# Optimization experiments

Hardware: AMD Instinct MI355X
Metric: run time of the kernel (lower is better)

The kernel has to match this reference:

```python
import math
import jax, jax.numpy as jnp
from jax import lax

D_MODEL = 1024
BATCH = 4
SEQ = 4096
DEPTH = 4

GRID_W = 64
CTX_LEN = 256
N_MIXERS = 3
D_FF = 4 * D_MODEL
EPS = 1e-6
ROPE_THETA = 10000.0

MLA_HEADS = 8
MLA_NOPE = 128
MLA_ROPE = 64
MLA_V = 128
MLA_Q_LORA = 384
MLA_KV_LORA = 256
MLA_SCALE = 1.0 / math.sqrt(MLA_NOPE + MLA_ROPE)
Q_BLOCK = 128

S5_GROUP = 16
S5_GROUPS = D_MODEL // S5_GROUP
S5_STATE = 64
S5_DT_MIN = 1e-3
S5_DT_MAX = 1e-1

LRU_WIDTH = 5 * D_MODEL // 4
LRU_BLOCKS = 10
LRU_BW = LRU_WIDTH // LRU_BLOCKS
LRU_C = 8.0
CONV_W = 4
CONV_LEFT = 1

N_A = (DEPTH + 2) // 3
N_B = (DEPTH + 1) // 3
N_C = DEPTH // 3


def rmsnorm(x, g):
    xf = x.astype(jnp.float32)
    inv = lax.rsqrt(jnp.mean(xf * xf, axis=-1, keepdims=True) + EPS)
    return (xf * inv * g.astype(jnp.float32)).astype(x.dtype)


def modulate(x, shift, scale):
    return x * (1 + scale) + shift


def sq_relu_mlp(h, w1, w2):
    return jnp.square(jax.nn.relu(h @ w1)) @ w2


def axial_rope_tables(n_tokens):
    rows = n_tokens // GRID_W
    row = jnp.repeat(jnp.arange(rows, dtype=jnp.float32), GRID_W)
    col = jnp.tile(jnp.arange(GRID_W, dtype=jnp.float32), rows)
    n_freq = MLA_ROPE // 4
    freqs = ROPE_THETA ** (-jnp.arange(n_freq, dtype=jnp.float32) / n_freq)
    ang_r = row[:, None] * freqs[None, :]
    ang_c = col[:, None] * freqs[None, :]
    ang = jnp.concatenate([ang_r, ang_r, ang_c, ang_c], axis=-1)
    return jnp.cos(ang), jnp.sin(ang)


def apply_axial_rope(x, cos, sin):
    x1, x2, x3, x4 = jnp.split(x, 4, axis=-1)
    rot = jnp.concatenate([-x2, x1, -x4, x3], axis=-1)
    return x * cos + rot * sin


def mla_queries(h, w_dq, g_q, w_uq, g_qk):
    bsz, n, _ = h.shape
    q = (rmsnorm(h @ w_dq, g_q) @ w_uq).reshape(bsz, n, MLA_HEADS, MLA_NOPE + MLA_ROPE)
    q_nope = rmsnorm(q[..., :MLA_NOPE], g_qk[0, :MLA_NOPE])
    q_rope = rmsnorm(q[..., MLA_NOPE:], g_qk[0, MLA_NOPE:])
    return q_nope, q_rope


def mla_keys(h, w_dkv, g_kv, w_ukv, g_qk):
    bsz, n, _ = h.shape
    kv = h @ w_dkv
    c_kv = rmsnorm(kv[..., :MLA_KV_LORA], g_kv)
    k_rope = rmsnorm(kv[..., MLA_KV_LORA:], g_qk[1, MLA_NOPE:])
    kvu = (c_kv @ w_ukv).reshape(bsz, n, MLA_HEADS, MLA_NOPE + MLA_V)
    k_nope = rmsnorm(kvu[..., :MLA_NOPE], g_qk[1, :MLA_NOPE])
    v = kvu[..., MLA_NOPE:]
    return k_nope, k_rope, v


def mla_attend(q_nope, q_rope, k_nope, k_rope, v):
    s = (jnp.einsum('bqhd,bkhd->bhqk', q_nope, k_nope)
         + jnp.einsum('bqhr,bkr->bhqk', q_rope, k_rope))
    p = jax.nn.softmax(s.astype(jnp.float32) * MLA_SCALE, axis=-1).astype(v.dtype)
    return jnp.einsum('bhqk,bkhd->bqhd', p, v)


def mla_mixer(h, hc, cos, sin, w_dq, g_q, w_uq, w_dkv, g_kv, w_ukv, g_qk, w_o, need_ctx):
    bsz, n_tok, _ = h.shape
    n_ctx = hc.shape[1]
    qn, qr = mla_queries(h, w_dq, g_q, w_uq, g_qk)
    qr = apply_axial_rope(qr, cos[:, None, :], sin[:, None, :])
    kn, kr, v = mla_keys(h, w_dkv, g_kv, w_ukv, g_qk)
    kr = apply_axial_rope(kr, cos, sin)
    ckn, ckr, cv = mla_keys(hc, w_dkv, g_kv, w_ukv, g_qk)
    kn_all = jnp.concatenate([ckn, kn], axis=1)
    kr_all = jnp.concatenate([ckr, kr], axis=1)
    v_all = jnp.concatenate([cv, v], axis=1)
    n_blk = n_tok // Q_BLOCK

    def to_blocks(t):
        return t.reshape((bsz, n_blk, Q_BLOCK) + t.shape[2:]).swapaxes(0, 1)

    o = lax.map(lambda qs: mla_attend(qs[0], qs[1], kn_all, kr_all, v_all),
                (to_blocks(qn), to_blocks(qr)))
    o = o.swapaxes(0, 1).reshape(bsz, n_tok, MLA_HEADS * MLA_V)
    y = o @ w_o
    yc = None
    if need_ctx:
        cqn, cqr = mla_queries(hc, w_dq, g_q, w_uq, g_qk)
        yc = mla_attend(cqn, cqr, ckn, ckr, cv).reshape(bsz, n_ctx, MLA_HEADS * MLA_V) @ w_o
    return y, yc


def _affine_combine(e1, e2):
    a1, b1 = e1
    a2, b2 = e2
    return a2 * a1, a2 * b1 + b2


def linear_scan(a, b, h0, reverse):
    if h0 is not None:
        edge = b.shape[1] - 1 if reverse else 0
        b = b.at[:, edge].add(a[:, edge] * h0)
    _, h = lax.associative_scan(_affine_combine, (a, b), axis=1, reverse=reverse)
    return h


def s5_discretize(a_re, a_im, log_dt, b_re, b_im):
    lam = lax.complex(a_re.astype(jnp.float32), a_im.astype(jnp.float32))
    dt = jnp.exp(log_dt.astype(jnp.float32))[:, None]
    a_bar = jnp.exp(lam * dt)
    b_mat = lax.complex(b_re.astype(jnp.float32), b_im.astype(jnp.float32))
    b_bar = ((a_bar - 1) / lam)[..., None] * b_mat
    return a_bar, b_bar


def s5_glu(y, w_glu, dtype):
    z = jax.nn.gelu(y).astype(dtype)
    zv, zg = jnp.split(z @ w_glu, 2, axis=-1)
    return zv * jax.nn.sigmoid(zg)


def s5_mixer(h, hc, a_re, a_im, log_dt, b_re, b_im, c_re, c_im, d, w_glu, need_ctx):
    bsz, n_tok, _ = h.shape
    n_ctx = hc.shape[1]
    hf = h.astype(jnp.float32)
    hcf = hc.astype(jnp.float32)
    dd = d.astype(jnp.float32)
    u = hf.reshape(bsz, n_tok, S5_GROUPS, S5_GROUP).astype(jnp.complex64)
    uc = hcf.reshape(bsz, n_ctx, S5_GROUPS, S5_GROUP).astype(jnp.complex64)
    y = hf * dd
    yc = hcf * dd if need_ctx else None
    for direction, reverse in enumerate((False, True)):
        a_bar, b_bar = s5_discretize(a_re[direction], a_im[direction], log_dt[direction],
                                     b_re[direction], b_im[direction])
        c_mat = lax.complex(c_re[direction].astype(jnp.float32), c_im[direction].astype(jnp.float32))
        sc = linear_scan(jnp.broadcast_to(a_bar, (1, n_ctx) + a_bar.shape),
                         jnp.einsum('blgi,gpi->blgp', uc, b_bar), None, reverse)
        s0 = sc[:, 0] if reverse else sc[:, -1]
        s = linear_scan(jnp.broadcast_to(a_bar, (1, n_tok) + a_bar.shape),
                        jnp.einsum('blgi,gpi->blgp', u, b_bar), s0, reverse)
        y = y + jnp.real(jnp.einsum('blgp,gip->blgi', s, c_mat)).reshape(bsz, n_tok, D_MODEL)
        if need_ctx:
            yc = yc + jnp.real(jnp.einsum('blgp,gip->blgi', sc, c_mat)).reshape(bsz, n_ctx, D_MODEL)
    out = s5_glu(y, w_glu, h.dtype)
    out_c = s5_glu(yc, w_glu, h.dtype) if need_ctx else None
    return out, out_c


def depthwise_conv(x, w, b):
    out = lax.conv_general_dilated(x, w[:, None, :], window_strides=(1,),
                                   padding=[(CONV_LEFT, CONV_W - 1 - CONV_LEFT)],
                                   dimension_numbers=('NWC', 'WIO', 'NWC'),
                                   feature_group_count=x.shape[-1])
    return out + b


def rglru_coeffs(x, w_gate, b_gate, lam):
    bsz, n, _ = x.shape
    xf = x.astype(jnp.float32)
    xb = xf.reshape(bsz, n, LRU_BLOCKS, LRU_BW)
    gates = jnp.einsum('blnj,gnjk->gblnk', xb, w_gate.astype(jnp.float32)).reshape(2, bsz, n, LRU_WIDTH)
    gates = gates + b_gate.astype(jnp.float32)[:, None, None, :]
    r = jax.nn.sigmoid(gates[0])
    i_gate = jax.nn.sigmoid(gates[1])
    log_a = -LRU_C * r * jax.nn.softplus(-lam.astype(jnp.float32))
    a = jnp.exp(log_a)
    b = jnp.sqrt(-jnp.expm1(2.0 * log_a)) * (i_gate * xf)
    return a, b


def lru_mixer(h, hc, w_in, conv_w, conv_b, w_gate, b_gate, lam, w_out, need_ctx):
    w_g, w_x = w_in[:, :LRU_WIDTH], w_in[:, LRU_WIDTH:]
    xr = depthwise_conv(h @ w_x, conv_w, conv_b)
    xrc = depthwise_conv(hc @ w_x, conv_w, conv_b)
    hs = None
    hsc = None
    for direction, reverse in enumerate((False, True)):
        ac, bc = rglru_coeffs(xrc, w_gate[direction], b_gate[direction], lam[direction])
        sc = linear_scan(ac, bc, None, reverse)
        s0 = sc[:, 0] if reverse else sc[:, -1]
        a, b = rglru_coeffs(xr, w_gate[direction], b_gate[direction], lam[direction])
        s = linear_scan(a, b, s0, reverse)
        hs = s if hs is None else hs + s
        hsc = sc if hsc is None else hsc + sc
    y = (jax.nn.gelu(h @ w_g) * hs.astype(h.dtype)) @ w_out
    yc = (jax.nn.gelu(hc @ w_g) * hsc.astype(hc.dtype)) @ w_out if need_ctx else None
    return y, yc


def setup_inputs(seed: int = 0) -> dict:
    key = jax.random.key(seed)
    keys = iter(jax.random.split(key, 48))
    f32 = jnp.float32
    D = D_MODEL

    def nrm(shape, scale=1.0):
        return jax.random.normal(next(keys), shape, f32) * scale

    def gain(shape):
        return 1.0 + nrm(shape, 0.02)

    n_idx = jnp.arange(S5_STATE, dtype=f32)
    lru_u = jax.random.uniform(next(keys), (N_C, 2, LRU_WIDTH), f32, 0.9, 0.999)
    lru_a = lru_u ** (1.0 / LRU_C)
    return {
        'x': nrm((BATCH, SEQ, D)),
        'c': nrm((BATCH, D)),
        'ctx': nrm((BATCH, CTX_LEN, D)),
        'c_ctx': nrm((D,)),
        'ada_w': nrm((DEPTH, D, 6 * D), 0.5 * D ** -0.5),
        'ada_b': nrm((DEPTH, 6 * D), 0.01),
        'norm_g': gain((DEPTH, 2, D)),
        'mla_w_dq': nrm((N_A, D, MLA_Q_LORA), D ** -0.5),
        'mla_g_q': gain((N_A, MLA_Q_LORA)),
        'mla_w_uq': nrm((N_A, MLA_Q_LORA, MLA_HEADS * (MLA_NOPE + MLA_ROPE)), MLA_Q_LORA ** -0.5),
        'mla_w_dkv': nrm((N_A, D, MLA_KV_LORA + MLA_ROPE), D ** -0.5),
        'mla_g_kv': gain((N_A, MLA_KV_LORA)),
        'mla_w_ukv': nrm((N_A, MLA_KV_LORA, MLA_HEADS * (MLA_NOPE + MLA_V)), MLA_KV_LORA ** -0.5),
        'mla_g_qk': gain((N_A, 2, MLA_NOPE + MLA_ROPE)),
        'mla_w_o': nrm((N_A, MLA_HEADS * MLA_V, D), (MLA_HEADS * MLA_V) ** -0.5),
        's5_a_re': -0.5 + nrm((N_B, 2, S5_GROUPS, S5_STATE), 0.01),
        's5_a_im': math.pi * n_idx + nrm((N_B, 2, S5_GROUPS, S5_STATE), 0.01),
        's5_log_dt': jax.random.uniform(next(keys), (N_B, 2, S5_GROUPS), f32,
                                        math.log(S5_DT_MIN), math.log(S5_DT_MAX)),
        's5_b_re': nrm((N_B, 2, S5_GROUPS, S5_STATE, S5_GROUP), (2 * S5_GROUP) ** -0.5),
        's5_b_im': nrm((N_B, 2, S5_GROUPS, S5_STATE, S5_GROUP), (2 * S5_GROUP) ** -0.5),
        's5_c_re': nrm((N_B, 2, S5_GROUPS, S5_GROUP, S5_STATE), S5_STATE ** -0.5),
        's5_c_im': nrm((N_B, 2, S5_GROUPS, S5_GROUP, S5_STATE), S5_STATE ** -0.5),
        's5_d': nrm((N_B, D)),
        's5_w_glu': nrm((N_B, D, 2 * D), D ** -0.5),
        'lru_w_in': nrm((N_C, D, 2 * LRU_WIDTH), D ** -0.5),
        'lru_conv_w': nrm((N_C, CONV_W, LRU_WIDTH), CONV_W ** -0.5),
        'lru_conv_b': nrm((N_C, LRU_WIDTH), 0.01),
# ... rest of the reference not shown
```

## Files before the change

### kernel.hip

```cpp
#include <hip/hip_runtime.h>
#include <hip/hip_cooperative_groups.h>
#include <cstdio>
#include <cstdint>
namespace cg = cooperative_groups;

#ifndef NAIVE_GEMM
#define NAIVE_GEMM 0
#endif

#define DI __device__ __forceinline__
#define LAS __attribute__((address_space(3)))
typedef unsigned short bf16_t;
typedef short bf16x8 __attribute__((ext_vector_type(8)));
typedef short s16x4 __attribute__((ext_vector_type(4)));
typedef float f32x4 __attribute__((ext_vector_type(4)));
typedef float f32x2 __attribute__((ext_vector_type(2)));
typedef float f32x16 __attribute__((ext_vector_type(16)));
typedef unsigned u32x4 __attribute__((ext_vector_type(4)));
typedef unsigned u32x2 __attribute__((ext_vector_type(2)));

constexpr int DM = 1024, NB = 4, SEQ = 4096, CTXL = 256, RPB = SEQ + CTXL  , MROWS = NB * RPB  ;
constexpr int NTHREADS = 512, NWAVES = 8;
constexpr int LRUW = 1280;
constexpr float EPS = 1e-6f;
constexpr float QSCALE = 0.07216878364870323f * 1.4426950408889634f;

constexpr size_t MiB = 1u << 20;
constexpr size_t WS_MOD = 1 * MiB;
constexpr size_t WS_ROPE = 1 * MiB + 512 * 1024;
constexpr size_t WS_S5C = 2 * MiB;
constexpr size_t WS_CTXLAT = 4 * MiB;
constexpr size_t WS_WMIX = 8 * MiB;
constexpr size_t WS_WMLP = 19 * MiB;
constexpr size_t WS_H = 35 * MiB;
constexpr size_t WS_T = 69 * MiB;
constexpr size_t WS_END = WS_T + 270 * MiB;
constexpr size_t T_DQKV = 0, T_CQ = 51 * MiB, T_CKV = 64 * MiB, T_KR = 73 * MiB, T_QPRE = 76 * MiB, T_KVPRE = 127 * MiB;
constexpr size_t T_Z = 0, T_S5E = 40 * MiB, T_S5S = 50 * MiB;
constexpr size_t T_GX = 0  , T_LA = 43 * MiB  , T_BB = 129 * MiB, T_XPRE = 43 * MiB  ,
                 T_XR = 215 * MiB, T_GH = 215 * MiB  , T_LP = 258 * MiB, T_LE = 261 * MiB, T_LS = 264 * MiB;
constexpr size_t LRU_DIRSTRIDE = 43 * MiB;
constexpr size_t T_HID = 0;
constexpr size_t T_SLAB_M = 140 * MiB  , T_SLAB_A = 200 * MiB  , T_SLAB_A_LRU = 172 * MiB  ;
constexpr size_t WM_D = 0  , WM_UQ = 1572864  , WM_UKV = WM_UQ + 1179648  , WM_O = WM_UKV + 1048576  ;
constexpr size_t WM_GLU = 0;
constexpr size_t WM_X = 0  , WM_G = 2621440, WM_GATE = 2 * 2621440  , WM_OUT = 3 * 2621440  ;

struct KArgs {
    const float* in[33];
    float* out;
    unsigned char* ws;
};
constexpr int PTAB_OFF = 163072;
struct Params {
    float* out;
    unsigned char* ws;
    const LAS unsigned long long* tab;
};
__device__ __forceinline__ const float* IN(const Params& p, int k) {
    const unsigned long long v = p.tab[k];
    const unsigned lo = __builtin_amdgcn_readfirstlane((unsigned)v), hi = __builtin_amdgcn_readfirstlane((unsigned)(v >> 32));
    return (const float*)(const __attribute__((address_space(1))) float*)(((unsigned long long)hi << 32) | lo);
}

DI float ZF() { float z; asm volatile("v_mov_b32 %0, 0" : "=v"(z)); return z; }
DI int TIDX() { int t = threadIdx.x; asm volatile("" : "+v"(t)); return t; }
DI int BIDX() { int t = blockIdx.x; asm volatile("" : "+s"(t)); return t; }
DI int GDIM() { int t = gridDim.x; asm volatile("" : "+s"(t)); return t; }
typedef __bf16 bf16x2_t __attribute__((ext_vector_type(2)));
DI unsigned pk2(float lo, float hi) { f32x2 v = {lo, hi}; bf16x2_t b = __builtin_convertvector(v, bf16x2_t); return __builtin_bit_cast(unsigned, b); }
DI unsigned f2bf(float f) { return pk2(f, 0.f) & 0xffffu; }
DI float bflo(unsigned w) { return __uint_as_float(w << 16); }
DI float bfhi(unsigned w) { return __uint_as_float(w & 0xffff0000u); }
DI float bf2f(bf16_t h) { return __uint_as_float((unsigned)h << 16); }
DI float wave_sum(float v) {
#pragma unroll
    for (int o = 32; o; o >>= 1) v += __shfl_xor(v, o);
    return v;
}
DI float sigmoidf_(float x) { return __builtin_amdgcn_rcpf(1.f + __builtin_amdgcn_exp2f(-1.4426950408889634f * x)); }
DI float gelu_tanh(float x) {
    const float t = fmaf(x * x, 0.10294324f, 2.3022082f); return x * __builtin_amdgcn_rcpf(1.f + __builtin_amdgcn_exp2f(-x * t));
}
#define LDS_FENCE() asm volatile("s_waitcnt lgkmcnt(0)" ::: "memory")

DI float* lat_row(const Params& p, int row) {
    const int b = row / RPB, rb = row - b * RPB;
    return rb < CTXL ? (float*)(p.ws + WS_CTXLAT) + (size_t)(b * CTXL + rb) * DM : p.out + (size_t)(b * SEQ + rb - CTXL) * DM;
}

DI void mod_phase(const Params& p, char* lds, int ml, int rank, int nr) {
    float* sv = (float*)lds;
    float* red = (float*)(lds + 20480);
    const int tid = TIDX();
    __syncthreads();
    for (int i = tid; i < 5 * 1024; i += NTHREADS) { const int mi = i >> 10, k = i & 1023; const float x = mi < 4 ? IN(p, 1)[mi * 1024 + k] : IN(p, 3)[k]; sv[i] = x / (1.f + __expf(-x)); }
    __syncthreads();
    float* modv = (float*)(p.ws + WS_MOD);
    for (int grp = rank; grp < 256; grp += nr) {
        const int ks = tid / 6, cq = tid - ks * 6;
        if (ks < 64) {
            const float* w = IN(p, 4) + (size_t)ml * 1024 * 6144 + (size_t)(ks * 16) * 6144 + grp * 24 + cq * 4;
            f32x4 a0 = {0, 0, 0, 0}, a1 = a0, a2 = a0, a3 = a0, a4 = a0;
            f32x4 wv[16];
#pragma unroll
            for (int u = 0; u < 16; ++u) wv[u] = *(const f32x4*)(w + (size_t)u * 6144);
#pragma unroll
            for (int u = 0; u < 16; ++u) { const int k = ks * 16 + u; a0 += sv[k] * wv[u]; a1 += sv[1024 + k] * wv[u]; a2 += sv[2048 + k] * wv[u]; a3 += sv[3072 + k] * wv[u]; a4 += sv[4096 + k] * wv[u]; }
            f32x4* r = (f32x4*)red + (ks * 6 + cq) * 5;
            r[0] = a0; r[1] = a1; r[2] = a2; r[3] = a3; r[4] = a4;
        }
        __syncthreads();
        if (tid < 480) {
            const int o = tid >> 4, part = tid & 15, q = o / 5, mi = o - q * 5;
            f32x4 s = {0, 0, 0, 0};
#pragma unroll
            for (int k2 = 0; k2 < 4; ++k2) s += ((const f32x4*)red)[((part * 4 + k2) * 6 + q) * 5 + mi];
#pragma unroll
            for (int d = 1; d < 16; d <<= 1) { s[0] += __shfl_xor(s[0], d); s[1] += __shfl_xor(s[1], d); s[2] += __shfl_xor(s[2], d); s[3] += __shfl_xor(s[3], d); }
            if (part == 0) { const int cc = grp * 24 + q * 4; *(f32x4*)(modv + (size_t)(mi * 4 + ml) * 6144 + cc) = s + *(const f32x4*)(IN(p, 5) + ml * 6144 + cc); }
        }
        __syncthreads();
    }
}

struct PrepCtx { char* ldsw; int gw, nw, lane, tcount; };
DI void prep_T(PrepCtx& c, const float* src, int lds_, int K, int N, bf16_t* dst, int ldd, int zero_delta = 0, int hi_stride = 32, const float* kscale = nullptr) {
    const int ntn = N / 64, nt = (K / 64) * ntn;
    unsigned* T = (unsigned*)c.ldsw;
    const int lane = c.lane, c4 = (lane & 15) * 4, r = lane >> 4, rr = lane >> 3, kc = lane & 7;
    int first = (c.gw - c.tcount) % c.nw; if (first < 0) first += c.nw;
    for (int t = first; t < nt; t += c.nw) {
        const int kt = t / ntn, nn = t - kt * ntn;
        const float* s = src + (size_t)(kt * 64 + 2 * r) * lds_ + nn * 64 + c4;
        f32x4 v0[8], v1[8];
#pragma unroll
        for (int i = 0; i < 8; ++i) { v0[i] = *(const f32x4*)(s + (size_t)(8 * i) * lds_); v1[i] = *(const f32x4*)(s + (size_t)(8 * i + 1) * lds_); }
        if (kscale) {
#pragma unroll
            for (int i = 0; i < 8; ++i) { v0[i] = v0[i] * kscale[kt * 64 + 2 * r + 8 * i]; v1[i] = v1[i] * kscale[kt * 64 + 2 * r + 8 * i + 1]; }
        }
        LDS_FENCE();
#pragma unroll
        for (int i = 0; i < 8; ++i)
#pragma unroll
            for (int e = 0; e < 4; ++e) T[(c4 + e) * 33 + 4 * i + r] = pk2(v0[i][e], v1[i][e]);
        LDS_FENCE();
#pragma unroll
        for (int i = 0; i < 8; ++i) {
            const unsigned* Tr = T + (8 * i + rr) * 33 + 4 * kc;
            const u32x4 w = {Tr[0], Tr[1], Tr[2], Tr[3]};
            const int nrow = 8 * i + rr;
            bf16_t* d = dst + (size_t)(nn * 64 + (nrow >> 5) * hi_stride + (nrow & 31)) * ldd + kt * 64 + 8 * kc;
            *(u32x4*)d = w;
            if (zero_delta) { const unsigned z = __float_as_uint(ZF()); *(u32x4*)(d + zero_delta) = (u32x4){z, z, z, z}; }
        }
    }
    c.tcount += nt;
}
DI void prep_zero_rows(bf16_t* dst, size_t nelem, int first_block = 0) {
    const size_t n8 = nelem / 8; const unsigned z0 = __float_as_uint(ZF()); const u32x4 z = {z0, z0, z0, z0};
    for (size_t i = (size_t)(BIDX() - first_block) * NTHREADS + TIDX(); i < n8; i += (size_t)(GDIM() - first_block) * NTHREADS) ((u32x4*)dst)[i] = z;
}
DI PrepCtx prep_ctx(char* lds, int first_block = 0) {
    PrepCtx c; const int wave = TIDX() >> 6; c.lane = TIDX() & 63; c.ldsw = lds + wave * 8448; c.gw = (BIDX() - first_block) * NWAVES + wave; c.nw = (GDIM() - first_block) * NWAVES; c.tcount = 0; return c;
}
DI void prep_mixer(const Params& p, int layer, char* lds, int first_block = 0) {
    PrepCtx c = prep_ctx(lds, first_block);
    unsigned char* wm = p.ws + WS_WMIX;
    const int kind = layer % 3, j = layer / 3;
    if (kind == 0) {
        bf16_t* Wd = (bf16_t*)(wm + WM_D);
        prep_T(c, IN(p, 7) + (size_t)j * 1024 * 384, 384, 1024, 384, Wd, 1024);
        prep_T(c, IN(p, 10) + (size_t)j * 1024 * 320, 320, 1024, 256, Wd + (size_t)512 * 1024, 1024);
        prep_T(c, IN(p, 10) + (size_t)j * 1024 * 320 + 256, 320, 1024, 64, Wd + (size_t)384 * 1024, 1024);
        prep_zero_rows(Wd + (size_t)448 * 1024, 64 * 1024, first_block);
        for (int hh = 0; hh < 8; ++hh) {
            const float* wsrc = IN(p, 9) + (size_t)j * 384 * 1536 + hh * 192;
            prep_T(c, wsrc, 1536, 384, 128, (bf16_t*)(wm + WM_UQ) + (size_t)(256 * (hh >> 1) + 128 * (hh & 1)) * 384, 384, 0, 32, IN(p, 8) + j * 384);
            prep_T(c, wsrc + 128, 1536, 384, 64, (bf16_t*)(wm + WM_UQ) + (size_t)(256 * (4 + (hh >> 2)) + 32 * (hh & 3)) * 384, 384, 0, 128, IN(p, 8) + j * 384);
        }
        prep_T(c, IN(p, 12) + (size_t)j * 256 * 2048, 2048, 256, 2048, (bf16_t*)(wm + WM_UKV), 256);
        prep_T(c, IN(p, 14) + (size_t)j * 1024 * 1024, 1024, 1024, 1024, (bf16_t*)(wm + WM_O), 1024);
    } else if (kind == 1) {
        bf16_t* Wg = (bf16_t*)(wm + WM_GLU);
        for (int pn = 0; pn < 8; ++pn)
            for (int bj = 0; bj < 2; ++bj)
                prep_T(c, IN(p, 23) + (size_t)j * 1024 * 2048 + bj * 1024 + 128 * pn, 2048, 1024, 128, Wg + (size_t)(256 * pn + 128 * bj) * 1024, 1024);
    } else {
        const float* win = IN(p, 24) + (size_t)j * 1024 * 2560;
        prep_T(c, win + 1280, 2560, 1024, 1280, (bf16_t*)(wm + WM_X), 1024);
        prep_T(c, win, 2560, 1024, 1280, (bf16_t*)(wm + WM_G), 1024);
        bf16_t* Wt = (bf16_t*)(wm + WM_GATE);
        const float* wg = IN(p, 27) + (size_t)j * 2 * 2 * 10 * 128 * 128;
        for (int pr = 0; pr < 5; ++pr)
            for (int bip = 0; bip < 2; ++bip)
                for (int dir = 0; dir < 2; ++dir)
                    for (int gate = 0; gate < 2; ++gate)
                        prep_T(c, wg + (size_t)(((dir * 2 + gate) * 10) + 2 * pr + bip) * 128 * 128, 128, 128, 128,
                               Wt + (size_t)(1024 * pr + ((bip * 2 + dir) * 2 + gate) * 128) * 256 + 128 * bip, 256, bip ? -128 : 128);
        prep_T(c, IN(p, 30) + (size_t)j * 1280 * 1024, 1024, 1280, 1024, (bf16_t*)(wm + WM_OUT), 1280);
    }
}
constexpr size_t T_WMLP1 = 250 * MiB;
DI bf16_t* mlp_wbuf(const Params& p, int layer) { return (bf16_t*)((layer & 1) ? p.ws + WS_T + T_WMLP1 : p.ws + WS_WMLP); }
DI void prep_mlp(const Params& p, int layer, char* lds, int first_block = 0) {
    PrepCtx c = prep_ctx(lds, first_block);
    bf16_t* W1 = mlp_wbuf(p, layer); bf16_t* W2 = W1 + (size_t)4096 * 1024;
    prep_T(c, IN(p, 31) + (size_t)layer * 1024 * 4096, 4096, 1024, 4096, W1, 1024);
    prep_T(c, IN(p, 32) + (size_t)layer * 4096 * 1024, 1024, 4096, 1024, W2, 4096);
}

DI void norm_phase(const Params& p, int layer, int which, bool first, bool latonly, int nslab, const float* slab, const float* sgate, bool glu) {
    const int lane = TIDX() & 63, gw = BIDX() * NWAVES + (TIDX() >> 6), nw = GDIM() * NWAVES;
    const float* modv = (const float*)(p.ws + WS_MOD);
    const float* g = IN(p, 6) + (size_t)(layer * 2 + which) * 1024;
    bf16_t* h = (bf16_t*)(p.ws + WS_H);
    for (int qd = gw; qd < NB * SEQ / 4; qd += nw) {
        const int b = qd / (SEQ / 4), t0 = (qd - b * (SEQ / 4)) * 4;
        float* lp = p.out + (size_t)(b * SEQ + t0) * DM;
        const float* src = first ? IN(p, 0) + (size_t)(b * SEQ + t0) * DM : lp;
        const float* md = modv + (size_t)(b * 4 + layer) * 6144 + which * 3072;
        f32x4 v[4][4]; float ss[4];
#pragma unroll
        for (int r = 0; r < 4; ++r)
#pragma unroll
            for (int j = 0; j < 4; ++j) v[r][j] = *(const f32x4*)(src + (size_t)r * DM + j * 256 + lane * 4);
        f32x4 mul[4], sh[4];
#pragma unroll
        for (int j = 0; j < 4; ++j) { const int col = j * 256 + lane * 4; mul[j] = *(const f32x4*)(g + col) * (1.f + *(const f32x4*)(md + 1024 + col)); sh[j] = *(const f32x4*)(md + col); }
#pragma unroll
        for (int r = 0; r < 4; ++r) { float a = 0.f;
#pragma unroll
            for (int j = 0; j < 4; ++j) a += v[r][j][0] * v[r][j][0] + v[r][j][1] * v[r][j][1] + v[r][j][2] * v[r][j][2] + v[r][j][3] * v[r][j][3];
            ss[r] = a; }
#pragma unroll
        for (int o = 32; o; o >>= 1) {
#pragma unroll
            for (int r = 0; r < 4; ++r) ss[r] += __shfl_xor(ss[r], o);
        }
        const size_t hrow = (size_t)(b * RPB + CTXL + t0);
#pragma unroll
        for (int r = 0; r < 4; ++r) {
            const float inv = rsqrtf(ss[r] * (1.f / 1024.f) + EPS);
#pragma unroll
            for (int j = 0; j < 4; ++j) {
                const int col = j * 256 + lane * 4;
                const f32x4 o = v[r][j] * inv * mul[j] + sh[j];
                u32x2 w = {pk2(o[0], o[1]), pk2(o[2], o[3])};
                *(u32x2*)(h + (hrow + r) * DM + col) = w;
            }
        }
    }
    if (latonly) return;
    const float* md = modv + (size_t)(4 * 4 + layer) * 6144 + which * 3072;
    for (int cr = gw; cr < NB * CTXL; cr += nw) {
        const int b = cr / CTXL, rb = cr - b * CTXL;
        float* lp = (float*)(p.ws + WS_CTXLAT) + (size_t)cr * DM;
        const float* src = first ? IN(p, 2) + (size_t)cr * DM : lp;
        f32x4 v[4]; float ss = 0.f;
#pragma unroll
        for (int j = 0; j < 4; ++j) v[j] = *(const f32x4*)(src + j * 256 + lane * 4);
        if (nslab) {
#pragma unroll
            for (int j = 0; j < 4; ++j) {
                const int col = j * 256 + lane * 4; f32x4 a = {0.f, 0.f, 0.f, 0.f};
                if (glu) {
                    const float* sp = slab + (size_t)cr * 2048 + (col >> 7) * 256 + (col & 127); f32x4 gz = {0.f, 0.f, 0.f, 0.f};
                    for (int ks = 0; ks < nslab; ++ks) { a += *(const f32x4*)(sp + (size_t)ks * 1024 * 2048); gz += *(const f32x4*)(sp + (size_t)ks * 1024 * 2048 + 128); }
#pragma unroll
                    for (int e = 0; e < 4; ++e) a[e] *= sigmoidf_(gz[e]);
                } else {
                    const float* sp = slab + (size_t)cr * 1024 + col;
// ... 1216 lines not shown
            f32x2 s = *(const f32x2*)(S + o);
            const bf16_t* la = (const bf16_t*)(p.ws + WS_T + T_LA) + rowoff; const bf16_t* bb = (const bf16_t*)(p.ws + WS_T + T_BB) + rowoff;
#pragma unroll
            for (int k0 = 0; k0 < LR_CH; k0 += 16) {
                unsigned lw[16], bw[16];
#pragma unroll
                for (int u = 0; u < 16; ++u) { lw[u] = *(const unsigned*)(la + (size_t)(k0 + u) * LRUW); bw[u] = *(const unsigned*)(bb + (size_t)(k0 + u) * LRUW); }
#pragma unroll
                for (int u = 0; u < 16; ++u) { s.x = __expf(bflo(lw[u])) * s.x + bflo(bw[u]); s.y = __expf(bfhi(lw[u])) * s.y + bfhi(bw[u]); fw[k0 + u] = s; }
            }
        }
        {
            const size_t o = ((size_t)((b * 2 + 1) * LR_NCH + c)) * LRUW + c2 * 2;
            f32x2 s = *(const f32x2*)(S + o);
            const bf16_t* la = (const bf16_t*)(p.ws + WS_T + T_LA + LRU_DIRSTRIDE) + rowoff; const bf16_t* bb = (const bf16_t*)(p.ws + WS_T + T_BB + LRU_DIRSTRIDE) + rowoff;
#pragma unroll
            for (int k0 = 0; k0 < LR_CH; k0 += 16) {
                unsigned lw[16], bw[16], gw_[16];
#pragma unroll
                for (int u = 0; u < 16; ++u) { const int t = LR_CH - 1 - (k0 + u); lw[u] = *(const unsigned*)(la + (size_t)t * LRUW); bw[u] = *(const unsigned*)(bb + (size_t)t * LRUW); gw_[u] = *(const unsigned*)(gx + rowoff + (size_t)t * LRUW); }
#pragma unroll
                for (int u = 0; u < 16; ++u) { const int t = LR_CH - 1 - (k0 + u);
                    s.x = __expf(bflo(lw[u])) * s.x + bflo(bw[u]); s.y = __expf(bfhi(lw[u])) * s.y + bfhi(bw[u]);
                    *(unsigned*)(gh + rowoff + (size_t)t * LRUW) = pk2(bflo(gw_[u]) * (fw[t].x + s.x), bfhi(gw_[u]) * (fw[t].y + s.y)); }
            }
        }
    }
}

#define XB_TMO      128
#define XB_XCNT(j)  (256  + 64 * (j))
#define XB_XSUB(j)  (1280 + 64 * (j))
#define XB_XGEN(j)  (2304 + 64 * (j))
#define XB_TOP      3328
#define XB_TOPGEN   3392
#define XCD_BAR_WORDS 3456
#define XB_SPIN_CAP (1u << 24)
DI unsigned xb_ld(unsigned* p)              { return __hip_atomic_load(p, __ATOMIC_RELAXED, __HIP_MEMORY_SCOPE_AGENT); }
DI unsigned xb_add(unsigned* p, unsigned v) { return __hip_atomic_fetch_add(p, v, __ATOMIC_RELAXED, __HIP_MEMORY_SCOPE_AGENT); }
DI unsigned xb_xcc_id() { return (unsigned)__builtin_amdgcn_s_getreg((3 << 11) | 20) & 0xFu; }
#define XB_SPIN(cond, bar) do { unsigned _sp = 0; while (cond) { __builtin_amdgcn_s_sleep(1); \
    if ((++_sp & 255u) == 0u) { if (xb_ld(&(bar)[XB_TMO])) break; if (_sp > XB_SPIN_CAP) { atomicAdd(&(bar)[XB_TMO], 1u); break; } } } } while (0)
struct XcdBarrier { unsigned* bar; unsigned x; volatile LAS unsigned* st; };
DI XcdBarrier xcd_barrier_post(unsigned* bar, volatile LAS unsigned* st) {
    XcdBarrier b; b.bar = bar; b.x = xb_xcc_id(); b.st = st;
    if (threadIdx.x == 0) (void)xb_add(&bar[XB_XCNT(b.x)], 1u);
    return b;
}
DI void xcd_barrier_complete(unsigned* bar, unsigned x, unsigned& nloc, unsigned& nx) {
    const unsigned G = gridDim.x * gridDim.y * gridDim.z;
    unsigned sum, cnt, mine, sp = 0u;
    for (;;) {
        sum = 0u; cnt = 0u; mine = 0u;
#pragma unroll
        for (unsigned j = 0; j < 16; ++j) { const unsigned c = xb_ld(&bar[XB_XCNT(j)]); sum += c; cnt += (c > 0u) ? 1u : 0u; mine = (j == x) ? c : mine; }
        if (sum == G) break;
        __builtin_amdgcn_s_sleep(1);
        if ((++sp & 255u) == 0u) { if (xb_ld(&bar[XB_TMO])) break; if (sp > XB_SPIN_CAP) { atomicAdd(&bar[XB_TMO], 1u); break; } }
    }
    nloc = mine > 0u ? mine : 1u; nx = cnt > 0u ? cnt : 1u;
}
DI void xcd_barrier(const XcdBarrier& b) {
    asm volatile("s_waitcnt vmcnt(0)" ::: "memory");
    __syncthreads();
    if (threadIdx.x == 0) {
        unsigned* bar = b.bar;
        __builtin_amdgcn_s_waitcnt(0);
        unsigned nloc = b.st[0], nx = b.st[1];
        if (nloc == 0u) { xcd_barrier_complete(bar, b.x, nloc, nx); b.st[0] = nloc; b.st[1] = nx; }
        const unsigned old = xb_add(&bar[XB_XSUB(b.x)], 1u);
        const unsigned gen = old / nloc;
        if (old + 1u == (gen + 1u) * nloc) {
            __builtin_amdgcn_fence(__ATOMIC_RELEASE, "agent");
            asm volatile("s_waitcnt vmcnt(0)" ::: "memory");
            const unsigned og = xb_add(&bar[XB_TOP], 1u);
            const unsigned tg = og / nx;
            if (og + 1u == (tg + 1u) * nx) xb_add(&bar[XB_TOPGEN], 1u);
            else XB_SPIN(xb_ld(&bar[XB_TOPGEN]) == tg, bar);
            __builtin_amdgcn_fence(__ATOMIC_ACQUIRE, "agent");
            xb_add(&bar[XB_XGEN(b.x)], 1u);
            asm volatile("s_waitcnt vmcnt(0)" ::: "memory");
        } else {
            XB_SPIN(xb_ld(&bar[XB_XGEN(b.x)]) == gen, bar);
            __builtin_amdgcn_fence(__ATOMIC_ACQUIRE, "agent");
            asm volatile("s_waitcnt vmcnt(0)" ::: "memory");
        }
    }
    __syncthreads();
}

enum { ST_INIT = 0, ST_NORM0, ST_NORM1, ST_GEMM, ST_A3, ST_A5, ST_ATTN, ST_S5P1, ST_S5P3, ST_CONV, ST_LRU1, ST_LRU3, ST_S5C, ST_LRUC, ST_S5 };
enum { G_DQKV = 0, G_UQ, G_UKV, G_WO, G_GLU, G_WX, G_WG, G_GATES, G_WOUT, G_W1, G_W2 };
struct Step { unsigned char type, layer, gid, ng; };
#define MLA_STEPS(L) {ST_NORM0, L, 0, 0}, {ST_GEMM, L, G_DQKV, 1}, {ST_GEMM, L, G_UQ, 2}, {ST_ATTN, L, 0, 0}, {ST_GEMM, L, G_WO, 1}, \
                     {ST_NORM1, L, 0, 0}, {ST_GEMM, L, G_W1, 1}, {ST_GEMM, L, G_W2, 1}
#define S5_STEPS(L)  {ST_NORM0, L, 0, 0}, {ST_S5, L, 0, 0}, {ST_GEMM, L, G_GLU, 1}, {ST_NORM1, L, 0, 0}, {ST_GEMM, L, G_W1, 1}, {ST_GEMM, L, G_W2, 1}
#define LRU_STEPS(L) {ST_NORM0, L, 0, 0}, {ST_GEMM, L, G_WX, 2}, {ST_CONV, L, 0, 0}, {ST_GEMM, L, G_GATES, 1}, {ST_LRU1, L, 0, 0}, {ST_LRUC, L, 0, 0}, {ST_LRU3, L, 0, 0}, {ST_GEMM, L, G_WOUT, 1}, \
                     {ST_NORM1, L, 0, 0}, {ST_GEMM, L, G_W1, 1}, {ST_GEMM, L, G_W2, 1}
__constant__ Step PROGRAM[] = { {ST_INIT, 0, 0, 0}, MLA_STEPS(0), S5_STEPS(1), LRU_STEPS(2), MLA_STEPS(3) };
constexpr int NSTEPS = 1 + 8 + 6 + 11 + 8;

#ifndef PROBE_MASK
#define PROBE_MASK 0
#endif
#ifndef PROBE_GMASK
#define PROBE_GMASK 0
#endif
#ifndef PROBE_REPS
#define PROBE_REPS 2
#endif
DI GemmD make_gemm(const Params& p, int gid, int layer, bool dry) {
    unsigned char* ws = p.ws; unsigned char* T = ws + WS_T; unsigned char* wm = ws + WS_WMIX;
    const bf16_t* H = (const bf16_t*)(ws + WS_H); const float* modv = (const float*)(ws + WS_MOD);
    const int lo = layer < 3 ? 0 : 1, j = layer / 3;
    GemmD g; g.koff_shift = 30; g.koff_mul = 0; g.out = nullptr; g.ldc = 0; g.gate = modv; g.gate_off = 2 * 1024; g.layer = layer; g.aux0 = nullptr; g.aux1 = nullptr; g.aux2 = nullptr; g.out2 = nullptr; g.latonly = lo; g.rev = 0; g.splitk = 0; g.slab = nullptr; g.res_x = nullptr;
    switch (gid) {
        case G_DQKV: g.A = H; g.lda = 1024; g.Bt = (const bf16_t*)(wm + WM_D); g.ldb = 1024; g.K = 1024; g.nN = 3; g.latonly = 0; g.kind = EPI_DQKV; g.aux0 = IN(p, 11) + j * 256; g.aux1 = IN(p, 13) + j * 384 + 192 + 128; break;
        case G_UQ: g.A = (const bf16_t*)(T + T_CQ); g.lda = 384; g.Bt = (const bf16_t*)(wm + WM_UQ); g.ldb = 384; g.K = 384; g.nN = 6; g.kind = EPI_QN; g.out = T + T_QPRE; g.ldc = 1536; g.aux0 = IN(p, 13) + j * 384; break;
        case G_UKV: g.A = (const bf16_t*)(T + T_CKV); g.lda = 256; g.Bt = (const bf16_t*)(wm + WM_UKV); g.ldb = 256; g.K = 256; g.nN = 8; g.latonly = 0; g.kind = EPI_KVN; g.out = T + T_KVPRE; g.ldc = 2048; g.aux0 = IN(p, 13) + j * 384 + 192; break;
        case G_WO: if (layer == 0) g.res_x = IN(p, 0); g.A = H; g.lda = 1024; g.Bt = (const bf16_t*)(wm + WM_O); g.ldb = 1024; g.K = 1024; g.nN = 4; g.kind = EPI_RES; g.splitk = 4; g.slab = (float*)(T + T_SLAB_A); break;
        case G_GLU: g.A = (const bf16_t*)(T + T_Z); g.lda = 1024; g.Bt = (const bf16_t*)(wm + WM_GLU); g.ldb = 1024; g.K = 1024; g.nN = 8; g.kind = EPI_GLU; g.splitk = 4; g.slab = (float*)(T + T_SLAB_A); break;
        case G_WX: g.A = H; g.lda = 1024; g.Bt = (const bf16_t*)(wm + WM_X); g.ldb = 1024; g.K = 1024; g.nN = 5; g.latonly = 0; g.kind = EPI_BF16; g.out = T + T_XPRE; g.ldc = LRUW; break;
        case G_GATES: g.A = (const bf16_t*)(T + T_XR); g.lda = LRUW; g.Bt = (const bf16_t*)(wm + WM_GATE); g.ldb = 256; g.K = 256; g.nN = 20; g.latonly = 0; g.kind = EPI_GATES; g.koff_shift = 2; g.koff_mul = 256;
            g.out = T + T_LA; g.out2 = T + T_BB; g.aux0 = IN(p, 28) + j * 4 * LRUW; g.aux1 = IN(p, 29) + j * 2 * LRUW; g.aux2 = T + T_XR; break;
        case G_WG: g.A = H; g.lda = 1024; g.Bt = (const bf16_t*)(wm + WM_G); g.ldb = 1024; g.K = 1024; g.nN = 5; g.latonly = 0; g.rev = 1; g.kind = EPI_GELUMUL; g.out = T + T_GX; g.ldc = LRUW; break;
        case G_WOUT: g.A = (const bf16_t*)(T + T_GH); g.lda = LRUW; g.Bt = (const bf16_t*)(wm + WM_OUT); g.ldb = LRUW; g.K = LRUW; g.nN = 4; g.kind = EPI_RES; g.splitk = 5; g.slab = (float*)(T + T_SLAB_A_LRU); break;
        case G_W1: g.A = H; g.lda = 1024; g.Bt = mlp_wbuf(p, layer); g.ldb = 1024; g.K = 1024; g.nN = 16; g.kind = EPI_RELU2; g.out = T + T_HID; g.ldc = 4096; break;
        default: g.A = (const bf16_t*)(T + T_HID); g.lda = 4096; g.Bt = mlp_wbuf(p, layer) + (size_t)4096 * 1024; g.ldb = 4096; g.K = 4096; g.nN = 4; g.kind = EPI_RES; g.gate_off = 5 * 1024; g.splitk = 16; g.slab = (float*)(T + T_SLAB_M); break;
    }
    if (dry && (g.kind == EPI_RES || g.kind == EPI_GLU)) { g.kind = EPI_RELU2; g.out = T + 204 * MiB; g.ldc = 1024; }
    return g;
}
constexpr int LDS_BYTES = 163840;

__global__ void __launch_bounds__(NTHREADS, 2) hybrid_fwd(KArgs ka) {
    extern __shared__ __attribute__((aligned(16))) unsigned char lds_raw[];
    char* lds = (char*)lds_raw;
    LAS unsigned char* ldsl = (LAS unsigned char*)lds_raw;
    if (threadIdx.x < 33) ((LAS unsigned long long*)(ldsl + PTAB_OFF))[threadIdx.x] = (unsigned long long)ka.in[threadIdx.x];
    if (threadIdx.x < 4) ((LAS unsigned*)(ldsl + PTAB_OFF + 512))[threadIdx.x] = 0u;
    __syncthreads();
    const XcdBarrier xbar = xcd_barrier_post((unsigned*)ka.ws, (volatile LAS unsigned*)(ldsl + PTAB_OFF + 512));
    for (int step = 0; step < NSTEPS; ++step) {
        Params p; p.tab = (const LAS unsigned long long*)(ldsl + PTAB_OFF);
        { unsigned long long oi = (unsigned long long)ka.out, wi = (unsigned long long)ka.ws;
          asm volatile("" : "+s"(oi), "+s"(wi));
          p.out = (float*)(__attribute__((address_space(1))) float*)oi; p.ws = (unsigned char*)(__attribute__((address_space(1))) unsigned char*)wi; }
        const Step st = PROGRAM[step];
        const int layer = st.layer, j = layer / 3; const bool need_ctx = layer < 3;
        const int nrep = (PROBE_MASK != 0 && ((PROBE_MASK >> st.type) & 1) && (st.type != ST_GEMM || ((PROBE_GMASK >> st.gid) & 1))) ? PROBE_REPS : 1;
        for (int rr = 0; rr < nrep; ++rr) {
        switch (st.type) {
#ifndef NO_INIT
            case ST_INIT: rope_table(p); s5v2::prep(p); prep_mixer(p, 0, lds); prep_mlp(p, 0, lds); break;
#endif
#ifndef NO_NORM
            case ST_NORM0: norm_phase(p, layer, 0, layer == 0, false, (layer > 0 && rr == 0) ? 16 : 0, (const float*)(p.ws + WS_T + T_SLAB_M), (const float*)(p.ws + WS_MOD) + (size_t)(4 * 4 + layer - 1) * 6144 + 5 * 1024, false); break;
            case ST_NORM1: norm_phase(p, layer, 1, false, !need_ctx, (need_ctx && rr == 0) ? (layer % 3 == 2 ? 5 : 4) : 0, (const float*)(p.ws + WS_T + (layer % 3 == 2 ? T_SLAB_A_LRU : T_SLAB_A)), (const float*)(p.ws + WS_MOD) + (size_t)(4 * 4 + layer) * 6144 + 2 * 1024, layer % 3 == 1); break;
#endif
#ifndef NO_GEMM
            case ST_GEMM: for (int gi = 0; gi < st.ng; ++gi) { const GemmD g = make_gemm(p, st.gid + gi, layer, rr != 0); gemm_phase(p, ldsl, g, st.gid + gi, layer, rr != 0); }
                if (st.gid == G_W1 && layer < 3 && rr == 0 && BIDX() >= 64) { prep_mixer(p, layer + 1, lds, 64); prep_mlp(p, layer + 1, lds, 64); }
                break;
#endif
#ifndef NO_ROWOP
            case ST_A3: mla_rowop_a3(p, j); break;
            case ST_A5: mla_rowop_a5(p, j, !need_ctx); break;
#endif
#ifndef NO_ATTN
            case ST_ATTN: attn_phase(p, need_ctx, lds); break;
#endif
#ifndef NO_S5
            case ST_S5: s5v2::phase(p, j, lds); break;
#endif
#ifndef NO_LRU
            case ST_CONV: lru_conv(p, j); break;
            case ST_LRU1: lru_pass1(p); break;
            case ST_LRUC: lru_carry(p); break;
            case ST_LRU3: lru_pass3(p, false); break;
#endif
            default: break;
        }
        if (rr == 0) {
            int ml0 = 0, ml1 = 0, rank = BIDX(), nr = GDIM(); const int bx = BIDX();
            if (GDIM() != 256) { if (st.type == ST_INIT) ml1 = 4; }
            else if (st.type == ST_INIT) ml1 = 1;
            else if (layer == 0 && st.type == ST_GEMM && st.gid == G_DQKV) { ml0 = 1; rank = bx - 204; nr = 52; ml1 = rank >= 0 ? 2 : 0; }
            else if (layer == 0 && st.type == ST_ATTN) { ml0 = 2; rank = bx - (bx >> 3) - 1; nr = 224; ml1 = (bx & 7) ? 3 : 0; }
            else if (layer == 1 && st.type == ST_GEMM && st.gid == G_GLU) { ml0 = 3; rank = bx - 128; nr = 128; ml1 = rank >= 0 ? 4 : 0; }
            for (int ml = ml0; ml < ml1; ++ml) mod_phase(p, lds, ml, rank, nr);
        }
        xcd_barrier(xbar);
        }
    }
}

extern "C" void kernel_launch(void* const* d_in, const int* in_sizes, int n_in, void* d_out, int out_size, void* d_ws, size_t ws_size, hipStream_t stream) {
    static int grid_blocks = 0;
    if (grid_blocks == 0) {
        if (n_in != 33 || out_size != NB * SEQ * DM || ws_size < WS_END) { fprintf(stderr, "kernel_launch: unexpected shapes n_in %d out %d ws %zu (need %zu)\n", n_in, out_size, ws_size, (size_t)WS_END); grid_blocks = -1; return; }
        int dev = 0, cus = 0, per_cu = 0;
        hipGetDevice(&dev);
        hipDeviceGetAttribute(&cus, hipDeviceAttributeMultiprocessorCount, dev);
        if (hipFuncSetAttribute((const void*)hybrid_fwd, hipFuncAttributeMaxDynamicSharedMemorySize, LDS_BYTES) != hipSuccess) { fprintf(stderr, "kernel_launch: hipFuncSetAttribute failed\n"); grid_blocks = -1; return; }
        if (hipOccupancyMaxActiveBlocksPerMultiprocessor(&per_cu, (const void*)hybrid_fwd, NTHREADS, LDS_BYTES) != hipSuccess || per_cu < 1) { fprintf(stderr, "kernel_launch: occupancy query failed (%d)\n", per_cu); per_cu = 1; (void)hipGetLastError(); }
        if (per_cu > 1) per_cu = 1;
        grid_blocks = cus * per_cu;
    }
    if (grid_blocks < 0) return;
    KArgs p{};
    for (int i = 0; i < 33; ++i) p.in[i] = (const float*)d_in[i];
    p.out = (float*)d_out; p.ws = (unsigned char*)d_ws;
    if (hipMemsetAsync(d_ws, 0, 16384, stream) != hipSuccess) { fprintf(stderr, "kernel_launch: memset of the barrier words failed\n"); return; }
    void* args[] = {&p};
    hipError_t e = hipLaunchCooperativeKernel((const void*)hybrid_fwd, dim3(grid_blocks), dim3(NTHREADS), args, LDS_BYTES, stream);
    if (e != hipSuccess) fprintf(stderr, "cooperative launch failed: %s (grid %d)\n", hipGetErrorString(e), grid_blocks);
}
```

Baseline: 3.499 ms.

## Compute all adaLN modulation layers in init step and drop final barrier

The adaLN modulation GEMV for all four layers now runs entirely in the init step, with each block covering 96 columns spanning layers instead of being spread over later steps on idle blocks. The per-thread K split becomes 16 slices of 64 rows, and the cross-slice reduction is a serial loop rather than a shuffle tree. The grid-wide barrier after the last step is skipped. This simplifies the schedule and removes one barrier, but it puts the full modulation work on the critical path of the init step instead of hiding it behind GEMM and attention phases.

```diff
diff --git a/kernel.hip b/kernel.hip
--- a/kernel.hip
+++ b/kernel.hip
@@ -89,36 +89,35 @@
     return rb < CTXL ? (float*)(p.ws + WS_CTXLAT) + (size_t)(b * CTXL + rb) * DM : p.out + (size_t)(b * SEQ + rb - CTXL) * DM;
 }
 
-DI void mod_phase(const Params& p, char* lds, int ml, int rank, int nr) {
+DI void mod_phase(const Params& p, char* lds) {
     float* sv = (float*)lds;
     float* red = (float*)(lds + 20480);
     const int tid = TIDX();
-    __syncthreads();
     for (int i = tid; i < 5 * 1024; i += NTHREADS) { const int mi = i >> 10, k = i & 1023; const float x = mi < 4 ? IN(p, 1)[mi * 1024 + k] : IN(p, 3)[k]; sv[i] = x / (1.f + __expf(-x)); }
     __syncthreads();
     float* modv = (float*)(p.ws + WS_MOD);
-    for (int grp = rank; grp < 256; grp += nr) {
-        const int ks = tid / 6, cq = tid - ks * 6;
-        if (ks < 64) {
-            const float* w = IN(p, 4) + (size_t)ml * 1024 * 6144 + (size_t)(ks * 16) * 6144 + grp * 24 + cq * 4;
+    for (int grp = BIDX(); grp < 256; grp += GDIM()) {
+        const int ks = tid / 24, cq = tid % 24;
+        const int col = grp * 96 + cq * 4, layer = col / 6144, cc = col % 6144;
+        if (ks < 16) {
+            const float* w = IN(p, 4) + (size_t)layer * 1024 * 6144 + cc;
             f32x4 a0 = {0, 0, 0, 0}, a1 = a0, a2 = a0, a3 = a0, a4 = a0;
-            f32x4 wv[16];
-#pragma unroll
-            for (int u = 0; u < 16; ++u) wv[u] = *(const f32x4*)(w + (size_t)u * 6144);
-#pragma unroll
-            for (int u = 0; u < 16; ++u) { const int k = ks * 16 + u; a0 += sv[k] * wv[u]; a1 += sv[1024 + k] * wv[u]; a2 += sv[2048 + k] * wv[u]; a3 += sv[3072 + k] * wv[u]; a4 += sv[4096 + k] * wv[u]; }
-            f32x4* r = (f32x4*)red + (ks * 6 + cq) * 5;
+            for (int k0 = ks * 64; k0 < ks * 64 + 64; k0 += 16) {
+                f32x4 wv[16];
+#pragma unroll
+                for (int u = 0; u < 16; ++u) wv[u] = *(const f32x4*)(w + (size_t)(k0 + u) * 6144);
+#pragma unroll
+                for (int u = 0; u < 16; ++u) { const int k = k0 + u; a0 += sv[k] * wv[u]; a1 += sv[1024 + k] * wv[u]; a2 += sv[2048 + k] * wv[u]; a3 += sv[3072 + k] * wv[u]; a4 += sv[4096 + k] * wv[u]; }
+            }
+            f32x4* r = (f32x4*)red + (ks * 24 + cq) * 5;
             r[0] = a0; r[1] = a1; r[2] = a2; r[3] = a3; r[4] = a4;
         }
         __syncthreads();
-        if (tid < 480) {
-            const int o = tid >> 4, part = tid & 15, q = o / 5, mi = o - q * 5;
-            f32x4 s = {0, 0, 0, 0};
-#pragma unroll
-            for (int k2 = 0; k2 < 4; ++k2) s += ((const f32x4*)red)[((part * 4 + k2) * 6 + q) * 5 + mi];
-#pragma unroll
-            for (int d = 1; d < 16; d <<= 1) { s[0] += __shfl_xor(s[0], d); s[1] += __shfl_xor(s[1], d); s[2] += __shfl_xor(s[2], d); s[3] += __shfl_xor(s[3], d); }
-            if (part == 0) { const int cc = grp * 24 + q * 4; *(f32x4*)(modv + (size_t)(mi * 4 + ml) * 6144 + cc) = s + *(const f32x4*)(IN(p, 5) + ml * 6144 + cc); }
+        if (tid < 120) {
+            const int q = tid / 5, mi = tid % 5; const int c2 = grp * 96 + q * 4, l2 = c2 / 6144, cc2 = c2 % 6144;
+            f32x4 s = *(const f32x4*)(IN(p, 5) + l2 * 6144 + cc2);
+            for (int k2 = 0; k2 < 16; ++k2) s += ((const f32x4*)red)[(k2 * 24 + q) * 5 + mi];
+            *(f32x4*)(modv + (size_t)(mi * 4 + l2) * 6144 + cc2) = s;
         }
         __syncthreads();
     }
@@ -1641,7 +1640,7 @@
         for (int rr = 0; rr < nrep; ++rr) {
         switch (st.type) {
 #ifndef NO_INIT
-            case ST_INIT: rope_table(p); s5v2::prep(p); prep_mixer(p, 0, lds); prep_mlp(p, 0, lds); break;
+            case ST_INIT: mod_phase(p, lds); rope_table(p); s5v2::prep(p); prep_mixer(p, 0, lds); prep_mlp(p, 0, lds); break;
 #endif
 #ifndef NO_NORM
             case ST_NORM0: norm_phase(p, layer, 0, layer == 0, false, (layer > 0 && rr == 0) ? 16 : 0, (const float*)(p.ws + WS_T + T_SLAB_M), (const float*)(p.ws + WS_MOD) + (size_t)(4 * 4 + layer - 1) * 6144 + 5 * 1024, false); break;
@@ -1670,16 +1669,7 @@
 #endif
             default: break;
         }
-        if (rr == 0) {
-            int ml0 = 0, ml1 = 0, rank = BIDX(), nr = GDIM(); const int bx = BIDX();
-            if (GDIM() != 256) { if (st.type == ST_INIT) ml1 = 4; }
-            else if (st.type == ST_INIT) ml1 = 1;
-            else if (layer == 0 && st.type == ST_GEMM && st.gid == G_DQKV) { ml0 = 1; rank = bx - 204; nr = 52; ml1 = rank >= 0 ? 2 : 0; }
-            else if (layer == 0 && st.type == ST_ATTN) { ml0 = 2; rank = bx - (bx >> 3) - 1; nr = 224; ml1 = (bx & 7) ? 3 : 0; }
-            else if (layer == 1 && st.type == ST_GEMM && st.gid == G_GLU) { ml0 = 3; rank = bx - 128; nr = 128; ml1 = rank >= 0 ? 4 : 0; }
-            for (int ml = ml0; ml < ml1; ++ml) mod_phase(p, lds, ml, rank, nr);
-        }
-        xcd_barrier(xbar);
+        if (step + 1 < NSTEPS) xcd_barrier(xbar);
         }
     }
 }
```

Result: no change. 3.510 ms (median of 2 runs) (+0.3%).
